# Performance work log

Hardware: AMD Instinct MI355X
Metric: run time of the kernel (lower is better)

Reference implementation:

```python
"""Hybrid decoder block: parallel multi-scale causal pooling mixer and native sparse attention (NSA),
merged by per-channel sigmoid gates (Griffin-style), followed by one output projection.

Inputs: x (BATCH, SEQ, D_MODEL) float32 plus per-layer parameters stacked over DEPTH.
Output: (BATCH, SEQ, D_MODEL) = final RMSNorm of the residual stream.
"""
import jax, jax.numpy as jnp
from jax import lax
import numpy as np

D_MODEL = 2048
BATCH = 1
SEQ = 8192
DEPTH = 1

POOL_WIDTH = D_MODEL // 2
POOL_WINDOWS = (2, 4, 8, 16)
N_POOL_GROUPS = len(POOL_WINDOWS)
POOL_GROUP = POOL_WIDTH // N_POOL_GROUPS
N_Q_HEADS = 16
N_KV_HEADS = 4
GROUP = N_Q_HEADS // N_KV_HEADS
HEAD_DIM = D_MODEL // N_Q_HEADS
NSA_WIDTH = N_Q_HEADS * HEAD_DIM
KV_WIDTH = N_KV_HEADS * HEAD_DIM
CMP_BLOCK = 32
CMP_STRIDE = 16
CMP_HIDDEN = 2 * HEAD_DIM
SEL_BLOCK = 64
N_SEL = 16
WINDOW = 512
Q_BLOCK = 128
ROPE_THETA = 10000.0
EPS = 1e-6
NEG = -1e30
FORCE = 1e6
N_BRANCHES = 2
IN_SPLITS = (POOL_WIDTH, POOL_WIDTH, NSA_WIDTH, KV_WIDTH, KV_WIDTH, KV_WIDTH, KV_WIDTH,
             KV_WIDTH, KV_WIDTH, NSA_WIDTH, 3 * N_Q_HEADS)
D_IN = sum(IN_SPLITS)


def rmsnorm(x, w):
    xf = x.astype(jnp.float32)
    y = xf * lax.rsqrt(jnp.mean(xf * xf, axis=-1, keepdims=True) + EPS)
    return (y * w.astype(jnp.float32)).astype(x.dtype)


def rope(x, pos):
    half = HEAD_DIM // 2
    inv = ROPE_THETA ** (-jnp.arange(half, dtype=jnp.float32) / half)
    ang = pos.astype(jnp.float32)[:, None] * inv[None, :]
    cos = jnp.cos(ang)[None, :, None, :]
    sin = jnp.sin(ang)[None, :, None, :]
    xf = x.astype(jnp.float32)
    x1, x2 = xf[..., :half], xf[..., half:]
    return jnp.concatenate([x1 * cos - x2 * sin, x2 * cos + x1 * sin], axis=-1).astype(x.dtype)


def pool_mixer(u, mix, scale):
    b, s, _ = u.shape
    ug = u.reshape(b, s, N_POOL_GROUPS, POOL_GROUP)
    uf = ug.astype(jnp.float32)
    c = jnp.pad(jnp.cumsum(uf, axis=1), ((0, 0), (1, 0), (0, 0), (0, 0)))
    t = np.arange(s)
    win = np.array(POOL_WINDOWS)
    lo = np.maximum(t[:, None] + 1 - win[None, :], 0)
    cnt = jnp.asarray(np.minimum(t[:, None] + 1, win[None, :]).astype(np.float32))
    c_lo = c[:, lo, np.arange(N_POOL_GROUPS)[None, :]]
    mean = (c[:, 1:] - c_lo) / cnt[None, :, :, None]
    pooled = (mean - uf).astype(u.dtype)
    z = jnp.einsum("bsgc,gcd->bsgd", pooled, mix).reshape(b, s, POOL_WIDTH)
    return z * scale


def compress(kraw, pe, w1, w2):
    s = kraw.shape[1]
    n_cmp = (s - CMP_BLOCK) // CMP_STRIDE + 1
    idx = np.arange(n_cmp)[:, None] * CMP_STRIDE + np.arange(CMP_BLOCK)[None, :]
    kb = kraw[:, idx] + pe[None, None, :, None, :]
    hdn = jax.nn.silu(jnp.einsum("bnlhd,ldf->bnhf", kb, w1))
    return jnp.einsum("bnhf,fe->bnhe", hdn, w2)


def nsa_attention(q, kc, vc, ks, vs, kw, vw, gates):
    b, s = q.shape[0], q.shape[1]
    n_cmp = kc.shape[1]
    n_blk = s // SEL_BLOCK
    n_sel = min(N_SEL, n_blk)
    scale = HEAD_DIM ** -0.5
    cmp_end = jnp.arange(n_cmp) * CMP_STRIDE + CMP_BLOCK - 1
    ratio = SEL_BLOCK // CMP_STRIDE
    sub = CMP_BLOCK // CMP_STRIDE
    sel_idx = (np.arange(n_blk)[:, None, None] * ratio + np.arange(ratio)[None, :, None]
               - np.arange(sub)[None, None, :]).reshape(n_blk, ratio * sub)
    sel_valid = jnp.asarray((sel_idx >= 0) & (sel_idx < n_cmp))
    sel_idx = np.clip(sel_idx, 0, n_cmp - 1)
    ks_blk = ks.reshape(b, n_blk, SEL_BLOCK, N_KV_HEADS, HEAD_DIM).transpose(0, 3, 1, 2, 4)
    vs_blk = vs.reshape(b, n_blk, SEL_BLOCK, N_KV_HEADS, HEAD_DIM).transpose(0, 3, 1, 2, 4)
    kw_pad = jnp.pad(kw, ((0, 0), (WINDOW, 0), (0, 0), (0, 0)))
    vw_pad = jnp.pad(vw, ((0, 0), (WINDOW, 0), (0, 0), (0, 0)))
    gather = jax.vmap(jax.vmap(lambda kt, ix: kt[ix]))
    jblk = jnp.arange(n_blk)

    def block(i):
        s0 = i * Q_BLOCK
        qb = lax.dynamic_slice_in_dim(q, s0, Q_BLOCK, axis=1)
        gb = lax.dynamic_slice_in_dim(gates, s0, Q_BLOCK, axis=1)
        tpos = s0 + jnp.arange(Q_BLOCK)
        sc = jnp.einsum("bqhgd,bnhd->bhgqn", qb, kc, preferred_element_type=jnp.float32) * scale
        cvalid = cmp_end[None, :] <= tpos[:, None]
        p_c = jnp.where(cvalid, jax.nn.softmax(jnp.where(cvalid, sc, NEG), axis=-1), 0.0)
        o_c = jnp.einsum("bhgqn,bnhe->bqhge", p_c.astype(vc.dtype), vc)
        imp_c = p_c.sum(axis=2)
        imp = jnp.where(sel_valid, imp_c[..., sel_idx], 0.0).sum(-1)
        jt = (tpos // SEL_BLOCK)[:, None]
        forced = (jblk[None, :] == 0) | (jblk[None, :] == jt) | (jblk[None, :] == jt - 1)
        imp = jnp.where(forced, FORCE, imp)
        imp = jnp.where(jblk[None, :] > jt, NEG, imp)
        _, top = lax.top_k(imp, n_sel)
        kg = gather(ks_blk, top)
        vg = gather(vs_blk, top)
        kpos = top[..., None] * SEL_BLOCK + jnp.arange(SEL_BLOCK)
        svalid = kpos <= tpos[None, None, :, None, None]
        ss = jnp.einsum("bqhgd,bhqnld->bhgqnl", qb, kg, preferred_element_type=jnp.float32) * scale
        ss = jnp.where(svalid[:, :, None], ss, NEG)
        p_s = jax.nn.softmax(ss.reshape(ss.shape[:4] + (-1,)), axis=-1).reshape(ss.shape)
        o_s = jnp.einsum("bhgqnl,bhqnle->bqhge", p_s.astype(vg.dtype), vg)
        kwb = lax.dynamic_slice_in_dim(kw_pad, s0, WINDOW + Q_BLOCK, axis=1)
        vwb = lax.dynamic_slice_in_dim(vw_pad, s0, WINDOW + Q_BLOCK, axis=1)
        wpos = s0 - WINDOW + jnp.arange(WINDOW + Q_BLOCK)
        diff = tpos[:, None] - wpos[None, :]
        wvalid = (diff >= 0) & (diff < WINDOW) & (wpos[None, :] >= 0)
        sw = jnp.einsum("bqhgd,bkhd->bhgqk", qb, kwb, preferred_element_type=jnp.float32) * scale
        p_w = jax.nn.softmax(jnp.where(wvalid, sw, NEG), axis=-1)
        o_w = jnp.einsum("bhgqk,bkhe->bqhge", p_w.astype(vwb.dtype), vwb)
        return gb[..., 0:1] * o_c + gb[..., 1:2] * o_s + gb[..., 2:3] * o_w

    out = lax.map(block, jnp.arange(s // Q_BLOCK))
    return out.transpose(1, 0, 2, 3, 4, 5).reshape(b, s, NSA_WIDTH)


def setup_inputs(seed: int = 0) -> dict:
    key = jax.random.key(seed)
    ks = jax.random.split(key, 20)
    f32 = jnp.float32
    nrm = lambda k, shape, fan: jax.random.normal(k, shape, f32) * (fan ** -0.5)
    L = DEPTH
    return {
        "x": jax.random.normal(ks[0], (BATCH, SEQ, D_MODEL), f32),
        "norm_w": 1.0 + 0.05 * jax.random.normal(ks[1], (L, D_MODEL), f32),
        "w_in": nrm(ks[2], (L, D_MODEL, D_IN), D_MODEL),
        "pool_mix": nrm(ks[3], (L, N_POOL_GROUPS, POOL_GROUP, POOL_GROUP), POOL_GROUP),
        "pool_scale": 1.0 + 0.1 * jax.random.normal(ks[4], (L, POOL_WIDTH), f32),
        "cmp_pe_k": 0.1 * jax.random.normal(ks[5], (L, CMP_BLOCK, HEAD_DIM), f32),
        "cmp_w1_k": nrm(ks[6], (L, CMP_BLOCK, HEAD_DIM, CMP_HIDDEN), CMP_BLOCK * HEAD_DIM),
        "cmp_w2_k": nrm(ks[7], (L, CMP_HIDDEN, HEAD_DIM), CMP_HIDDEN),
        "cmp_pe_v": 0.1 * jax.random.normal(ks[8], (L, CMP_BLOCK, HEAD_DIM), f32),
        "cmp_w1_v": nrm(ks[9], (L, CMP_BLOCK, HEAD_DIM, CMP_HIDDEN), CMP_BLOCK * HEAD_DIM),
        "cmp_w2_v": nrm(ks[10], (L, CMP_HIDDEN, HEAD_DIM), CMP_HIDDEN),
        "w_pool_out": nrm(ks[11], (L, POOL_WIDTH, D_MODEL), POOL_WIDTH),
        "w_nsa_out": nrm(ks[12], (L, NSA_WIDTH, D_MODEL), NSA_WIDTH),
        "w_merge": nrm(ks[13], (L, D_MODEL, N_BRANCHES * D_MODEL), D_MODEL),
        "b_merge": 0.01 * jax.random.normal(ks[14], (L, N_BRANCHES * D_MODEL), f32),
        "w_out": nrm(ks[15], (L, D_MODEL, D_MODEL), D_MODEL),
        "final_norm_w": 1.0 + 0.05 * jax.random.normal(ks[16], (D_MODEL,), f32),
    }


def reference(x, norm_w, w_in, pool_mix, pool_scale, cmp_pe_k, cmp_w1_k, cmp_w2_k,
              cmp_pe_v, cmp_w1_v, cmp_w2_v, w_pool_out, w_nsa_out, w_merge, b_merge,
              w_out, final_norm_w):
    b, s, _ = x.shape
    pos = jnp.arange(s)
    n_cmp = (s - CMP_BLOCK) // CMP_STRIDE + 1
    cmp_pos = jnp.arange(n_cmp) * CMP_STRIDE + CMP_BLOCK - 1
    split_at = np.cumsum(IN_SPLITS)[:-1].tolist()
    for layer in range(DEPTH):
        h = rmsnorm(x, norm_w[layer])
        proj = h @ w_in[layer]
        (u_pool, g_pool, q, kc_raw, vc_raw, k_sel, v_sel, k_win, v_win,
         g_nsa, g_br) = jnp.split(proj, split_at, axis=-1)
        y_pool = pool_mixer(u_pool, pool_mix[layer], pool_scale[layer]) * jax.nn.silu(g_pool)
        y_a = y_pool @ w_pool_out[layer]
        heads = lambda t, n: t.reshape(b, s, n, HEAD_DIM)
        qh = rope(heads(q, N_Q_HEADS), pos).reshape(b, s, N_KV_HEADS, GROUP, HEAD_DIM)
        kc = rope(compress(heads(kc_raw, N_KV_HEADS), cmp_pe_k[layer], cmp_w1_k[layer],
                           cmp_w2_k[layer]), cmp_pos)
        vc = compress(heads(vc_raw, N_KV_HEADS), cmp_pe_v[layer], cmp_w1_v[layer], cmp_w2_v[layer])
        ksh = rope(heads(k_sel, N_KV_HEADS), pos)
        kwh = rope(heads(k_win, N_KV_HEADS), pos)
        gates = jax.nn.sigmoid(g_br).reshape(b, s, N_KV_HEADS, GROUP, 3)
        o_nsa = nsa_attention(qh, kc, vc, ksh, heads(v_sel, N_KV_HEADS), kwh,
                              heads(v_win, N_KV_HEADS), gates)
        y_b = (o_nsa * jax.nn.silu(g_nsa)) @ w_nsa_out[layer]
        gm = jax.nn.sigmoid(h @ w_merge[layer] + b_merge[layer]).reshape(b, s, N_BRANCHES, D_MODEL)
        merged = gm[:, :, 0] * y_a + gm[:, :, 1] * y_b
        x = x + merged @ w_out[layer]
    return rmsnorm(x, final_norm_w)
```

## Files before the change

### kernel.hip

```cpp
#include <hip/hip_runtime.h>
#include <cstdio>
#include <cstdint>

#define LAS __attribute__((address_space(3)))
#define GAS __attribute__((address_space(1)))
typedef unsigned short bf16_t;
typedef short bf16x8 __attribute__((ext_vector_type(8)));
typedef short s16x4 __attribute__((ext_vector_type(4)));
typedef float f32x4 __attribute__((ext_vector_type(4)));
typedef float f32x16 __attribute__((ext_vector_type(16)));
typedef unsigned u32x4 __attribute__((ext_vector_type(4)));
typedef unsigned u32x2 __attribute__((ext_vector_type(2)));
typedef float f32x2_t __attribute__((ext_vector_type(2)));
typedef __bf16 bf16x2_t __attribute__((ext_vector_type(2)));

#ifndef EXP_QKT2
#define EXP_QKT2 0
#endif
#ifndef DUP_PHASE
#define DUP_PHASE -1
#endif
#ifndef N_LAUNCHES_PER_PHASE
#define N_LAUNCHES_PER_PHASE 0
#endif

constexpr int S = 8192, DM = 2048, NCAT = 13568;
constexpr int HD = 128, NKV = 4, NCMP = 511;
constexpr float EPS = 1e-6f;

constexpr size_t MiB = 1u << 20;
constexpr size_t WS_CTL = 0, CTL_BYTES = 1 * MiB;
constexpr size_t WS_WCAT = 1 * MiB;
constexpr size_t WS_SLAB = WS_WCAT;
constexpr size_t WS_ONSA = WS_WCAT;
constexpr size_t WS_MIXT = 54 * MiB;
constexpr size_t WS_WPOT = 55 * MiB;
constexpr size_t WS_WNOT = 59 * MiB;
constexpr size_t WS_WOT  = 67 * MiB;
constexpr size_t WS_W1KT = 75 * MiB, WS_W1VT = 77 * MiB;
constexpr size_t WS_W2KT = 79 * MiB, WS_W2VT = 79 * MiB + 65536;
constexpr size_t WS_B1P  = 80 * MiB + 262144;
constexpr size_t WS_B1   = 79 * MiB + 131072 + 32768;
constexpr size_t WS_KC   = 79 * MiB + 262144, WS_VC = 79 * MiB + 786432;
constexpr size_t WS_ROPE = 81 * MiB;
constexpr size_t WS_SSQ  = 85 * MiB;
constexpr size_t WS_H    = 86 * MiB;
constexpr size_t WS_U    = 118 * MiB, WS_GP = 134 * MiB;
constexpr size_t WS_YAG  = WS_U;
constexpr size_t WS_Q    = 150 * MiB;
constexpr size_t WS_KCR  = 182 * MiB, WS_VCR = 190 * MiB, WS_KS = 198 * MiB, WS_VS = 206 * MiB, WS_KW = 214 * MiB, WS_VW = 222 * MiB;
constexpr size_t WS_GN   = 230 * MiB;
constexpr size_t WS_GBR  = 262 * MiB;
constexpr size_t WS_END  = 266 * MiB;
constexpr int CW_BAR = 4096;

constexpr int RING_BYTES = 131072;
constexpr int LDSCTL_OFF = RING_BYTES, MISC_OFF = LDSCTL_OFF + 320;
constexpr int LDS_BYTES = 147456;
constexpr int NWAVES = 8;

#define LDS_WAIT() asm volatile("s_waitcnt lgkmcnt(0)" ::: "memory")
#define VM_WAIT() asm volatile("s_waitcnt vmcnt(0)" ::: "memory")

__device__ __forceinline__ unsigned cvtpk(float lo, float hi) { f32x2_t v = {lo, hi}; bf16x2_t b = __builtin_convertvector(v, bf16x2_t); return __builtin_bit_cast(unsigned, b); }
__device__ __forceinline__ float bf2f(unsigned short h) { return __builtin_bit_cast(float, (unsigned)h << 16); }
__device__ __forceinline__ float bflo(unsigned w) { return __builtin_bit_cast(float, w << 16); }
__device__ __forceinline__ float bfhi(unsigned w) { return __builtin_bit_cast(float, w & 0xffff0000u); }
__device__ __forceinline__ float sigmoidf_(float x) { return __builtin_amdgcn_rcpf(1.0f + __expf(-x)); }
__device__ __forceinline__ float siluf_(float x) { return x * __builtin_amdgcn_rcpf(1.0f + __expf(-x)); }
__device__ __forceinline__ int otid() { int t = threadIdx.x; asm volatile("" : "+v"(t)); return t; }
__device__ __forceinline__ unsigned dpp_x1(unsigned v) { return __builtin_amdgcn_update_dpp(0u, v, 0xB1, 0xF, 0xF, false); }
__device__ __forceinline__ unsigned dpp_x2(unsigned v) { return __builtin_amdgcn_update_dpp(0u, v, 0x4E, 0xF, 0xF, false); }
__device__ __forceinline__ unsigned dpp_m8(unsigned v) { return __builtin_amdgcn_update_dpp(0u, v, 0x141, 0xF, 0xF, false); }
__device__ __forceinline__ float dpp_x1f(float v) { return __uint_as_float(dpp_x1(__float_as_uint(v))); }
__device__ __forceinline__ int crow(int r, int hi) { return (r & 3) + 8 * (r >> 2) + 4 * hi; }
__device__ __forceinline__ float wave_sum(float v) {
#pragma unroll
    for (int o = 1; o < 64; o <<= 1) v += __shfl_xor(v, o);
    return v;
}

#define XB_TMO      128
#define XB_XCNT(j)  (256  + 64 * (j))
#define XB_XSUB(j)  (1280 + 64 * (j))
#define XB_XGEN(j)  (2304 + 64 * (j))
#define XB_TOP      3328
#define XB_TOPGEN   3392
#define XCD_BAR_WORDS 3456
#define XB_SPIN_CAP (1u << 18)
__device__ __forceinline__ unsigned xb_ld(unsigned* p)              { return __hip_atomic_load(p, __ATOMIC_RELAXED, __HIP_MEMORY_SCOPE_AGENT); }
__device__ __forceinline__ unsigned xb_add(unsigned* p, unsigned v) { return __hip_atomic_fetch_add(p, v, __ATOMIC_RELAXED, __HIP_MEMORY_SCOPE_AGENT); }
__device__ __forceinline__ unsigned xb_xcc_id() { return (unsigned)__builtin_amdgcn_s_getreg((3 << 11) | 20) & 0xFu; }
#define XB_SPIN(cond, bar) do { unsigned _sp = 0; while (cond) { __builtin_amdgcn_s_sleep(1); \
    if ((++_sp & 255u) == 0u) { if (xb_ld(&(bar)[XB_TMO])) break; if (_sp > XB_SPIN_CAP) { atomicAdd(&(bar)[XB_TMO], 1u); break; } } } } while (0)
struct XcdBarrier { unsigned* bar; unsigned x; volatile LAS unsigned* st; };
__device__ __forceinline__ XcdBarrier xcd_barrier_post(unsigned* bar, volatile LAS unsigned* st) {
    XcdBarrier b; b.bar = bar; b.x = xb_xcc_id(); b.st = st;
// ... 223 lines not shown
#pragma unroll
            for (int b = 0; b < 2; ++b)
#pragma unroll
                for (int m = 0; m < 4; ++m)
#pragma unroll
                    for (int n = 0; n < 2; ++n) acc[a][b][m][n] = (f32x4){0.f, 0.f, 0.f, 0.f};
        cA = nA; cB = nB; kind = 1; PG8_MKOFF(voffA, voffB, g1); hA = hA1; hB = hB1;
        if (wr == 1) PG8_BAR;
    }
    PG8_WAIT_V(0);
    PG8_BAR;
#undef PG8_SA
#undef PG8_SB
#undef PG8_STAGE
#undef PG8_LDA
#undef PG8_LDB
#undef PG8_MMA
#undef PG8_WAIT_V
#undef PG8_WAIT_L
#undef PG8_BAR
#undef PG8_SCHED
#undef PG8_MKOFF
}
}

typedef f32x4 Acc[2][2][4][2];
__device__ __forceinline__ u32x4 pack8(f32x4 a, f32x4 b) { u32x4 w; w.x = cvtpk(a[0], a[1]); w.y = cvtpk(a[2], a[3]); w.z = cvtpk(b[0], b[1]); w.w = cvtpk(b[2], b[3]); return w; }
__device__ __forceinline__ void unpack8(u32x4 w, f32x4& a, f32x4& b) { a = (f32x4){bflo(w.x), bfhi(w.x), bflo(w.y), bfhi(w.y)}; b = (f32x4){bflo(w.z), bfhi(w.z), bflo(w.w), bfhi(w.w)}; }

struct EpiInProj {
    unsigned char* ws; bf16_t* gm; const float* bmerge;
    __device__ __forceinline__ void operator()(const Acc& acc, const pg8::Unit& u, int wr, int wc, int fr, int fq) const {
        const int pn = u.pn;
        bf16_t* dst; int ldc, cb, mode; size_t bjs = 128;
        if (pn < 4)       { dst = (bf16_t*)(ws + WS_U);   ldc = 1024; cb = pn * 256;        mode = 0; }
        else if (pn < 8)  { dst = (bf16_t*)(ws + WS_GP);  ldc = 1024; cb = (pn - 4) * 256;  mode = 1; }
        else if (pn < 16) { dst = (bf16_t*)(ws + WS_Q);   ldc = 2048; cb = (pn - 8) * 256;  mode = 3; }
        else if (pn < 28) { const int k = (pn - 16) >> 1; dst = (bf16_t*)(ws + WS_KCR + (size_t)k * (8 * MiB)); ldc = 512; cb = ((pn - 16) & 1) * 256; mode = (k == 2 || k == 4) ? 3 : 0;
                            if (k < 2) { ldc = 128; cb = 0; bjs = (size_t)S * 128; dst += (size_t)((pn - 16) & 1) * 2 * S * 128; } }
        else if (pn < 36) { dst = (bf16_t*)(ws + WS_GN);  ldc = 2048; cb = (pn - 28) * 256; mode = 1; }
        else if (pn < 52) { dst = gm;                     ldc = 4096; cb = (pn - 36) * 256; mode = 2; }
        else              { dst = (bf16_t*)(ws + WS_GBR); ldc = 256;  cb = 0;               mode = 4; }
        const int row0 = u.pm * 256 + wr * 64 + fr, cl = wc * 32 + 8 * fq, col0 = cb + cl;
        const float* rcos = (const float*)(ws + WS_ROPE); const float* rsin = rcos + (size_t)S * 64;
#pragma unroll
        for (int ai = 0; ai < 2; ++ai)
#pragma unroll
            for (int m = 0; m < 4; ++m) {
                const int row = row0 + ai * 128 + m * 16;
                bf16_t* rowp = dst + (size_t)row * ldc + col0;
                f32x4 cs0, cs1, sn0, sn1;
                if (mode == 3) { const int i0 = (cl & 127) >> 1; cs0 = *(const f32x4*)(rcos + (size_t)row * 64 + i0); sn0 = *(const f32x4*)(rsin + (size_t)row * 64 + i0); }
#pragma unroll
                for (int bj = 0; bj < 2; ++bj) {
                    f32x4 v0 = acc[ai][bj][m][0], v1 = acc[ai][bj][m][1];
                    if (mode == 1) { for (int e = 0; e < 4; ++e) { v0[e] = siluf_(v0[e]); v1[e] = siluf_(v1[e]); } }
                    else if (mode == 2 || mode == 4) { if (mode == 2) { v0 = v0 + *(const f32x4*)(bmerge + col0 + bj * 128); v1 = v1 + *(const f32x4*)(bmerge + col0 + bj * 128 + 4); } for (int e = 0; e < 4; ++e) { v0[e] = sigmoidf_(v0[e]); v1[e] = sigmoidf_(v1[e]); } }
                    else if (mode == 3) {
                        f32x4 o0, o1;
                        o0[0] = v0[0] * cs0[0] - v0[1] * sn0[0]; o0[1] = v0[1] * cs0[0] + v0[0] * sn0[0];
                        o0[2] = v0[2] * cs0[1] - v0[3] * sn0[1]; o0[3] = v0[3] * cs0[1] + v0[2] * sn0[1];
                        o1[0] = v1[0] * cs0[2] - v1[1] * sn0[2]; o1[1] = v1[1] * cs0[2] + v1[0] * sn0[2];
                        o1[2] = v1[2] * cs0[3] - v1[3] * sn0[3]; o1[3] = v1[3] * cs0[3] + v1[2] * sn0[3];
                        v0 = o0; v1 = o1;
                    }
                    *(u32x4*)(rowp + bj * bjs) = pack8(v0, v1);
                }
            }
    }
};
struct EpiYa {
    bf16_t* yag; const bf16_t* gm;
    __device__ __forceinline__ void operator()(const Acc& acc, const pg8::Unit& u, int wr, int wc, int fr, int fq) const {
        const int row0 = u.pm * 256 + wr * 64 + fr, col0 = u.pn * 256 + wc * 32 + 8 * fq;
#pragma unroll
        for (int ai = 0; ai < 2; ++ai)
#pragma unroll
            for (int m = 0; m < 4; ++m) { int ro_ = ai * 128 + m * 16; asm volatile("" : "+v"(ro_)); const size_t r = (size_t)(row0 + ro_);
#pragma unroll
                for (int bj = 0; bj < 2; ++bj) { f32x4 g0, g1; unpack8(*(const u32x4*)(gm + r * 4096 + col0 + bj * 128), g0, g1);
                    *(u32x4*)(yag + r * 2048 + col0 + bj * 128) = pack8(acc[ai][bj][m][0] * g0, acc[ai][bj][m][1] * g1); } }
    }
};
struct EpiYb {
    bf16_t* merged; const bf16_t* yag; const bf16_t* gm;
    __device__ __forceinline__ void operator()(const Acc& acc, const pg8::Unit& u, int wr, int wc, int fr, int fq) const {
        const int row0 = u.pm * 256 + wr * 64 + fr, col0 = u.pn * 256 + wc * 32 + 8 * fq;
#pragma unroll
        for (int ai = 0; ai < 2; ++ai)
#pragma unroll
            for (int m = 0; m < 4; ++m) { int ro_ = ai * 128 + m * 16; asm volatile("" : "+v"(ro_)); const size_t r = (size_t)(row0 + ro_);
#pragma unroll
                for (int bj = 0; bj < 2; ++bj) { f32x4 g0, g1, y0, y1; unpack8(*(const u32x4*)(gm + r * 4096 + 2048 + col0 + bj * 128), g0, g1);
                    unpack8(*(const u32x4*)(yag + r * 2048 + col0 + bj * 128), y0, y1);
                    *(u32x4*)(merged + r * 2048 + col0 + bj * 128) = pack8(y0 + acc[ai][bj][m][0] * g0, y1 + acc[ai][bj][m][1] * g1); } }
    }
};
struct EpiYaYb {
    EpiYa ya; EpiYb yb;
// ... 160 lines not shown
        if (r < I_PO) { transpose_item(a.in[11], 2048, 2048, (bf16_t*)(ws + WS_WPOT), 1024, 0, false, scr, r / 64, r % 64, lane); continue; } r -= I_PO;
        if (r < I_NO) { transpose_item(a.in[12], 2048, 2048, (bf16_t*)(ws + WS_WNOT), 2048, 0, false, scr, r / 64, r % 64, lane); continue; } r -= I_NO;
        transpose_item(a.in[15], 2048, 2048, (bf16_t*)(ws + WS_WOT), 2048, 0, false, scr, r / 64, r % 64, lane);
    }
}

template <int W>
__device__ __forceinline__ void ypool_item(const bf16_t* __restrict__ U, const bf16_t* __restrict__ GP, bf16_t* __restrict__ Y, const float* __restrict__ scale, int c, int t0) {
    u32x4 x[W + 7], gq[8];
#pragma unroll
    for (int k = 0; k < W + 7; ++k) { const int r = t0 - (W - 1) + k; x[k] = r >= 0 ? *(const u32x4*)(U + (size_t)r * 1024 + c) : (u32x4){0u, 0u, 0u, 0u}; }
#pragma unroll
    for (int k = 0; k < 8; ++k) gq[k] = *(const u32x4*)(GP + (size_t)(t0 + k) * 1024 + c);
    const f32x4 sc0 = *(const f32x4*)(scale + c), sc1 = *(const f32x4*)(scale + c + 4);
    f32x4 s0 = {0.f, 0.f, 0.f, 0.f}, s1 = s0, a0, a1;
#pragma unroll
    for (int k = 0; k < W - 1; ++k) { unpack8(x[k], a0, a1); s0 = s0 + a0; s1 = s1 + a1; }
#pragma unroll
    for (int k = 0; k < 8; ++k) { const int t = t0 + k;
        unpack8(x[W - 1 + k], a0, a1); s0 = s0 + a0; s1 = s1 + a1;
        const int cnt = (t + 1 < W) ? t + 1 : W; const float ic = 1.0f / (float)cnt;
        f32x4 g0, g1; unpack8(gq[k], g0, g1);
        *(u32x4*)(Y + (size_t)t * 1024 + c) = pack8((s0 * ic - a0) * sc0 * g0, (s1 * ic - a1) * sc1 * g1);
        f32x4 b0, b1; unpack8(x[k], b0, b1); s0 = s0 - b0; s1 = s1 - b1; }
}
__device__ __forceinline__ void p2_ypool(const Frame& F, unsigned char* ws, const float* __restrict__ scale, int cw, int NCW) {
    const bf16_t* __restrict__ U = (const bf16_t*)(ws + WS_U); const bf16_t* __restrict__ GP = (const bf16_t*)(ws + WS_GP); bf16_t* __restrict__ Y = (bf16_t*)(ws + WS_H + 16 * MiB);
    for (int wi = cw; wi < 4 * 512; wi += NCW) {
        const int g = wi & 3, t0 = ((wi >> 2) * 2 + (F.lane >> 5)) * 8, c = (g * 32 + (F.lane & 31)) * 8;
        if (g == 0) ypool_item<2>(U, GP, Y, scale, c, t0); else if (g == 1) ypool_item<4>(U, GP, Y, scale, c, t0);
        else if (g == 2) ypool_item<8>(U, GP, Y, scale, c, t0); else ypool_item<16>(U, GP, Y, scale, c, t0);
    }
}
__device__ __forceinline__ void p3_compress2(const Frame& F, unsigned char* ws, int cwg, int NCWG) {
    const int tid = F.tid, lane = F.lane, r = lane & 31, hh = lane >> 5, wave = F.wave;
    const float* rcos = (const float*)(ws + WS_ROPE); const float* rsin = rcos + (size_t)S * 64;
    LAS bf16_t* hl = (LAS bf16_t*)F.lds;
    for (int it = cwg; it < 128; it += NCWG) {
        const int which = it >> 6, rt = it & 63;
        { const int row = tid >> 4, f0 = (tid & 15) * 16;
          const float* sl = (const float*)(ws + WS_SLAB) + ((size_t)(which * NSPLIT) * 2048 + rt * 32 + row) * 256 + f0; const float* b1 = (const float*)(ws + WS_B1) + which * 256 + f0;
          f32x4 s[4];
#pragma unroll
          for (int q = 0; q < 4; ++q) s[q] = *(const f32x4*)(b1 + 4 * q);
#pragma unroll
          for (int ks = 0; ks < NSPLIT; ++ks)
#pragma unroll
              for (int q = 0; q < 4; ++q) s[q] = s[q] + *(const f32x4*)(sl + (size_t)ks * 2048 * 256 + 4 * q);
#pragma unroll
          for (int q = 0; q < 4; ++q)
#pragma unroll
              for (int e = 0; e < 4; ++e) s[q][e] = siluf_(s[q][e]);
          *(LAS u32x4*)(hl + row * 264 + f0) = pack8(s[0], s[1]); *(LAS u32x4*)(hl + row * 264 + f0 + 8) = pack8(s[2], s[3]); }
        __syncthreads();
        if (wave < 4) {
            const int ct = wave, row = rt * 32 + r;
            const bf16_t* W2 = (const bf16_t*)(ws + (which ? WS_W2VT : WS_W2KT)) + (size_t)(ct * 32 + r) * 256 + hh * 8;
            f32x16 acc = f32x16{};
#pragma unroll 4
            for (int k = 0; k < 16; ++k) acc = __builtin_amdgcn_mfma_f32_32x32x16_bf16(*(const bf16x8*)(W2 + k * 16), *(const LAS bf16x8*)(hl + r * 264 + k * 16 + hh * 8), acc, 0, 0, 0);
            const int n = row & 511; bf16_t* dst = (bf16_t*)(ws + (which ? WS_VC : WS_KC)) + (size_t)row * 128 + ct * 32 + 4 * hh;
            const int pos = (16 * n + 31) > S - 1 ? S - 1 : 16 * n + 31;
#pragma unroll
            for (int gq = 0; gq < 4; ++gq) {
                float v0 = acc[4 * gq], v1 = acc[4 * gq + 1], v2 = acc[4 * gq + 2], v3 = acc[4 * gq + 3];
                if (which == 0) { const int i = (ct * 32 + 8 * gq + 4 * hh) >> 1; const float c0 = rcos[(size_t)pos * 64 + i], s0 = rsin[(size_t)pos * 64 + i], c1 = rcos[(size_t)pos * 64 + i + 1], s1 = rsin[(size_t)pos * 64 + i + 1];
// ... 157 lines not shown
                      LADD(imp + 2 * k, (unsigned)(a_ * 67108864.f + 0.5f)); LADD(imp + 2 * k + 1, (unsigned)(e_ * 67108864.f + 0.5f)); }
                    { const float e_ = p1[4 * k + 3], a_ = 2.f * (p1[4 * k] + p1[4 * k + 1] + p1[4 * k + 2]) + e_;
                      LADD(imp + 8 + 2 * k, (unsigned)(a_ * 67108864.f + 0.5f)); LADD(imp + 8 + 2 * k + 1, (unsigned)(e_ * 67108864.f + 0.5f)); } } }
            pack_p(p0, p1, pa0, pa1, pa2, pa3); }
        else { const float pmax = rowmax32(p0, p1); float mn, alpha;
            if (__builtin_expect(__all((pmax - m_reg) * SCALE <= THR), 1)) { mn = m_reg; alpha = 1.f; }
            else { mn = fmaxf(m_reg, pmax); alpha = __builtin_amdgcn_exp2f((m_reg - mn) * C2); m_reg = mn; }
            const float mnL = -mn * C2;
#pragma unroll
            for (int r = 0; r < 16; ++r) { p0[r] = __builtin_amdgcn_exp2f(fmaf(p0[r], C2, mnL)); p1[r] = __builtin_amdgcn_exp2f(fmaf(p1[r], C2, mnL)); }
            l_reg = l_reg * alpha + rowsum32(p0, p1);
            pack_p(p0, p1, pa0, pa1, pa2, pa3);
            if (__any(alpha < 1.f)) { if (hi == 0) al_l[r32] = alpha; asm volatile("s_waitcnt lgkmcnt(0)" ::: "memory");
#pragma unroll
                for (int d_ = 0; d_ < 4; ++d_)
#pragma unroll
                    for (int r = 0; r < 16; ++r) o[d_][r] *= al_l[crow(r, hi)]; } }
        if (HASV && !late) { SBAR(); pv_tile(o, vb0 + vof, pa0, pa1, pa2, pa3, vfe); }
        const int kn = kof ^ SHM_K, vn = (vof == 2 * SHM_V) ? 0 : vof + SHM_V;
        if (idx + 1 < NT) { SWRITE(kn, vn); }
        __syncthreads();
        vprev = vof; kof = kn; vof = vn;
    }
    if (HASV) { if (late) { SBAR(); VF8 vf; pv_read0(vf, vb0 + vprev); pv_tile(o, vb0 + vprev, pa0, pa1, pa2, pa3, vf); } __syncthreads(); }
    st.m = m_reg; st.l = l_reg;
#undef SLOAD
#undef SWRITE
#undef st_k0
#undef st_k1
#undef st_v0
#undef st_v1
}

template <int MODE>
__device__ __forceinline__ void branch_out(LAS unsigned char* lds, const f32x16* o, float rowscale, bf16_t* onsa_w, const bf16_t* gn_w) {
    const int tid = otid(), wid = __builtin_amdgcn_readfirstlane(tid >> 6), lane = tid & 63, r32 = lane & 31, hi = lane >> 5;
    LAS float* li_l = (LAS float*)(lds + L_WS) + wid * 64;
    if (hi == 0) li_l[r32] = rowscale; asm volatile("s_waitcnt lgkmcnt(0)" ::: "memory");
    LAS unsigned* stg = (LAS unsigned*)(lds + wid * 8192);
#pragma unroll
    for (int r = 0; r < 16; ++r) { const int orow = crow(r, hi); const float sc = li_l[orow];
#pragma unroll
        for (int d0 = 0; d0 < 4; ++d0) { const float v = o[d0][r] * sc; const float vn = dpp_x1f(v);
            if ((r32 & 1) == 0) stg[orow * 64 + d0 * 16 + (r32 >> 1)] = cvtpk(v, vn); } }
    asm volatile("s_waitcnt lgkmcnt(0)" ::: "memory");
    u32x4 val[8], prev[8], gq[8];
#pragma unroll
    for (int i = 0; i < 8; ++i) val[i] = *(const LAS u32x4*)(stg + (i * 4 + (lane >> 4)) * 64 + (lane & 15) * 4);
    int rb = lane >> 4; asm volatile("" : "+v"(rb));
    bf16_t* gp_ = onsa_w + (size_t)rb * 2048 + (lane & 15) * 8; const bf16_t* gg_ = gn_w + (size_t)rb * 2048 + (lane & 15) * 8;
    if (MODE >= 1) {
#pragma unroll
        for (int i = 0; i < 8; ++i) prev[i] = *(const u32x4*)(gp_ + (size_t)i * 4 * 2048); }
    if (MODE == 2) {
#pragma unroll
        for (int i = 0; i < 8; ++i) gq[i] = *(const u32x4*)(gg_ + (size_t)i * 4 * 2048); }
#pragma unroll
    for (int i = 0; i < 8; ++i) { u32x4 w = val[i];
        if (MODE >= 1) { f32x4 a0, a1, b0, b1; unpack8(val[i], a0, a1); unpack8(prev[i], b0, b1); a0 = a0 + b0; a1 = a1 + b1;
            if (MODE == 2) { f32x4 g0, g1; unpack8(gq[i], g0, g1); a0 = a0 * g0; a1 = a1 * g1; }
            w = pack8(a0, a1); }
        *(u32x4*)(gp_ + (size_t)i * 4 * 2048) = w; }
    __syncthreads();
}

__device__ __forceinline__ void attn_unit(LAS unsigned char* lds, unsigned char* ws, int h, int Tq) {
    const int tid = otid(), wid = __builtin_amdgcn_readfirstlane(tid >> 6), lane = tid & 63, r32 = lane & 31, hi = lane >> 5;
    const int g = wid >> 1, tl = (wid & 1) * 32 + r32, t = Tq * 64 + tl, hq = 4 * h + g;
    const bf16_t* Q = (const bf16_t*)(ws + WS_Q); const bf16_t* GBR = (const bf16_t*)(ws + WS_GBR);
    bf16_t* onsa_w = (bf16_t*)(ws + WS_ONSA) + (size_t)(Tq * 64 + (wid & 1) * 32) * 2048 + hq * 128; const bf16_t* gn_w = (const bf16_t*)(ws + WS_GN) + (size_t)(Tq * 64 + (wid & 1) * 32) * 2048 + hq * 128;
    bf16x8 qr[8];
#pragma unroll
    for (int d0 = 0; d0 < 8; ++d0) qr[d0] = *(const bf16x8*)(Q + (size_t)t * 2048 + hq * 128 + d0 * 16 + hi * 8);
    const float g_c = bf2f(GBR[(size_t)t * 256 + hq * 3 + 0]), g_s = bf2f(GBR[(size_t)t * 256 + hq * 3 + 1]), g_w = bf2f(GBR[(size_t)t * 256 + hq * 3 + 2]);
    const bool big = Tq >= 16;
    LAS unsigned* IMP = (LAS unsigned*)(lds + L_IMP);
    if (big) { for (int i = tid; i < 64 * IMP_LD; i += 512) IMP[i] = 0u; }
    const u32x4 nosel = {0u, 0u, 0u, 0u};
    f32x16 o[4]; Stage sg;
    {
        const bf16_t* Kc = (const bf16_t*)(ws + WS_KC) + (size_t)h * 512 * 128; const bf16_t* Vc = (const bf16_t*)(ws + WS_VC) + (size_t)h * 512 * 128;
        const int ntc = ((4 * Tq + 2) >> 6) + 1;
        RowState stc{-1e30f, 0.f};
        stage_load(sg, Kc, Vc, 128, 0, false);
        attn_pass<M_C1>(lds, Kc, Vc, 128, 0, ntc, qr, t, Tq, nosel, stc, 0.f, o, false, sg);
        stage_load(sg, Kc, Vc, 128, 0, true);
        const float invl = stc.l > 0.f ? 1.0f / stc.l : 0.f;
#pragma unroll
        for (int d = 0; d < 4; ++d) o[d] = f32x16{};
        attn_pass<M_C2>(lds, Kc, Vc, 128, 0, ntc, qr, t, Tq, nosel, stc, invl, o, big, sg);
        stage_load(sg, (const bf16_t*)(ws + WS_KS) + h * 128, (const bf16_t*)(ws + WS_VS) + h * 128, 512, 0, true);
        branch_out<0>(lds, o, g_c, onsa_w, gn_w);
    }
    {
        LAS unsigned short* SELM = (LAS unsigned short*)(lds + L_SELM);
        int tok = tid >> 3, sub = tid & 7; asm volatile("" : "+v"(tok), "+v"(sub));
        unsigned bits = 0u;
        if (big) {
            unsigned kv[16];
#pragma unroll
            for (int e = 0; e < 16; ++e) { const int j = sub * 16 + e; const unsigned v = IMP[tok * IMP_LD + j]; kv[e] = (j >= 1 && j <= Tq - 2) ? v + 1u : 0u; }
            for (int round = 0; round < 13; ++round) {
                unsigned bv = kv[0]; int bj = 0;
#pragma unroll
                for (int e = 1; e < 16; ++e) { const bool gt = kv[e] > bv; bv = gt ? kv[e] : bv; bj = gt ? e : bj; }
                bj += sub * 16;
#pragma unroll
                for (int st_ = 0; st_ < 3; ++st_) { const unsigned ov = st_ == 0 ? dpp_x1(bv) : st_ == 1 ? dpp_x2(bv) : dpp_m8(bv); const int oj = (int)(st_ == 0 ? dpp_x1((unsigned)bj) : st_ == 1 ? dpp_x2((unsigned)bj) : dpp_m8((unsigned)bj));
                    const bool take = (ov > bv) || (ov == bv && oj < bj); bv = take ? ov : bv; bj = take ? oj : bj; }
                const int we = (bv != 0u && (bj >> 4) == sub) ? (bj & 15) : -1;
#pragma unroll
                for (int e = 0; e < 16; ++e) { const bool hit = (we == e); bits |= hit ? (1u << e) : 0u; kv[e] = hit ? 0u : kv[e]; }
            }
#pragma unroll
            for (int e = 0; e < 16; ++e) { const int j = sub * 16 + e; if (j == 0 || j == Tq - 1 || j == Tq) bits |= 1u << e; }
        } else {
#pragma unroll
            for (int e = 0; e < 16; ++e) { const int j = sub * 16 + e; if (j <= Tq) bits |= 1u << e; }
        }
        SELM[tok * 8 + sub] = (unsigned short)bits;
        __syncthreads();
    }
    const u32x4 sel = *(const LAS u32x4*)(lds + L_SELM + tl * 16);
    {
        RowState sts{-1e30f, 0.f};
#pragma unroll
        for (int d = 0; d < 4; ++d) o[d] = f32x16{};
        attn_pass<M_S>(lds, (const bf16_t*)(ws + WS_KS) + h * 128, (const bf16_t*)(ws + WS_VS) + h * 128, 512, 0, Tq + 1, qr, t, Tq, sel, sts, 0.f, o, false, sg);
        stage_load(sg, (const bf16_t*)(ws + WS_KW) + h * 128, (const bf16_t*)(ws + WS_VW) + h * 128, 512, Tq >= 8 ? Tq - 8 : 0, true);
        branch_out<1>(lds, o, sts.l > 0.f ? g_s / sts.l : 0.f, onsa_w, gn_w);
    }
    {
        RowState stw{-1e30f, 0.f};
#pragma unroll
        for (int d = 0; d < 4; ++d) o[d] = f32x16{};
        attn_pass<M_W>(lds, (const bf16_t*)(ws + WS_KW) + h * 128, (const bf16_t*)(ws + WS_VW) + h * 128, 512, Tq >= 8 ? Tq - 8 : 0, Tq + 1, qr, t, Tq, sel, stw, 0.f, o, false, sg);
        branch_out<2>(lds, o, stw.l > 0.f ? g_w / stw.l : 0.f, onsa_w, gn_w);
    }
}
#undef KSWZ
#undef SBAR
}

constexpr int NPHASE = 8;
__global__ void __launch_bounds__(NWAVES * 64, 2) mega_fwd(Args args) {
    extern __shared__ __attribute__((aligned(16))) unsigned char lds[];
    Frame F;
    F.lds = (LAS unsigned char*)lds;
    F.tid = threadIdx.x; F.lane = F.tid & 63; F.wave = __builtin_amdgcn_readfirstlane(F.tid >> 6);
    F.G = gridDim.x; { const int bx = blockIdx.x; F.vcu = (F.G % 8 == 0) ? (bx % 8) * (F.G / 8) + bx / 8 : bx; }
    volatile LAS unsigned* MISC = (volatile LAS unsigned*)(F.lds + MISC_OFF);
    unsigned char* ws = args.ws;
    for (int u = F.tid; u < (LDS_BYTES - LDSCTL_OFF) / 4; u += NWAVES * 64) ((LAS unsigned*)(F.lds + LDSCTL_OFF))[u] = 0u;
    __syncthreads();
    XcdBarrier bar; bar.bar = (unsigned*)(ws + WS_CTL) + CW_BAR; bar.x = 0; bar.st = nullptr;
#if !N_LAUNCHES_PER_PHASE
    bar = xcd_barrier_post((unsigned*)(ws + WS_CTL) + CW_BAR, MISC + 8);
#endif
    const int lo = args.ph_lo, hi = args.ph_hi;
#define IN(k) (lo <= (k) && (k) < hi && (F.tid = otid(), F.lane = F.tid & 63, true))
#define SEAM(k) do { if (IN(k) && IN((k) + 1)) xcd_barrier(bar); } while (0)
    bf16_t* const GM = (bf16_t*)args.out;

    for (int rep_ = 0; rep_ < (DUP_PHASE == 0 ? 2 : 1); ++rep_) if (IN(0)) { if (rep_) xcd_barrier(bar); p0_prologue(F, args); } SEAM(0);
    for (int rep_ = 0; rep_ < (DUP_PHASE == 1 ? 2 : 1); ++rep_) if (IN(1)) { if (rep_) xcd_barrier(bar);
        pg8::Gemm g{(const bf16_t*)(ws + WS_H), (const bf16_t*)(ws + WS_WCAT), 2048, 2048, 2048};
        pg8::StaticOrder So; So.init(S, NCAT, F.G, (int)blockIdx.x);
        EpiInProj E{ws, GM, args.in[14]};
        pg8::AddrAffine AD{(size_t)256 * 2048 * 2, (size_t)256 * 2048 * 2};
        pg8::gemm_phase<EpiInProj, true>(F.lds, g, So, E, AD);
        { const int nun = (So.nwg + F.G - 1) / F.G, full = So.nwg - (nun - 1) * F.G;
          const int base = full < F.G ? full : 0; if ((int)blockIdx.x >= base) p1_late_weights(F, args, ((int)blockIdx.x - base) * NWAVES + F.wave, (F.G - base) * NWAVES); }
    } SEAM(1);
    for (int rep_ = 0; rep_ < (DUP_PHASE == 2 ? 2 : 1); ++rep_) if (IN(2)) { if (rep_) xcd_barrier(bar);
        pg8::Gemm g{(const bf16_t*)(ws + WS_KCR), (const bf16_t*)(ws + WS_W1KT), 2048, 4096, 4096 / NSPLIT};
        pg8::StaticOrder So; So.init(16 * 256, NSPLIT * 256, F.G, (int)blockIdx.x);
        EpiSlab E{(float*)(ws + WS_SLAB)};
        pg8::AddrCmp AD{(4096 / NSPLIT) / 64};
        pg8::gemm_phase<EpiSlab, false>(F.lds, g, So, E, AD);
        { const int base = F.G > So.nwg ? So.nwg : 0; if ((int)blockIdx.x >= base) p2_ypool(F, ws, args.in[4], ((int)blockIdx.x - base) * NWAVES + F.wave, (F.G - base) * NWAVES); }
        if (blockIdx.x == F.G - 1) { const float* b1p = (const float*)(ws + WS_B1P); float* b1 = (float*)(ws + WS_B1); const int t = F.tid; float s = 0.f;
            for (int c = 0; c < 64; ++c) s += b1p[((t >> 8) * 64 + c) * 256 + (t & 255)];
            b1[t] = s; }
    } SEAM(2);
    for (int rep_ = 0; rep_ < (DUP_PHASE == 3 ? 2 : 1); ++rep_) if (IN(3)) { if (rep_) xcd_barrier(bar);
        p3_compress2(F, ws, (int)blockIdx.x, F.G);
    } SEAM(3);
    for (int rep_ = 0; rep_ < (DUP_PHASE == 5 ? 2 : 1); ++rep_) if (IN(5)) { if (rep_) xcd_barrier(bar);
        for (int p = F.vcu; p < 256; p += F.G) {
#pragma unroll 1
            for (int i = 0; i < 2; ++i) { const int h = p >> 6, x = p & 63; nsa::attn_unit(F.lds, ws, h, i ? x : 127 - x); } }
    } SEAM(5);
    for (int rep_ = 0; rep_ < (DUP_PHASE == 6 ? 2 : 1); ++rep_) if (IN(6)) { if (rep_) xcd_barrier(bar);
        pg8::Gemm ga{(const bf16_t*)(ws + WS_H + 16 * MiB), (const bf16_t*)(ws + WS_WPOT), 1024, 1024, 1024};
        pg8::Gemm gb{(const bf16_t*)(ws + WS_ONSA), (const bf16_t*)(ws + WS_WNOT), 2048, 2048, 2048};
        pg8::StaticOrder So; So.init(S, 2048, F.G, (int)blockIdx.x);
        EpiYaYb E{EpiYa{(bf16_t*)(ws + WS_YAG), GM}, EpiYb{(bf16_t*)(ws + WS_H), (const bf16_t*)(ws + WS_YAG), GM}};
        pg8::gemm_phase2<EpiYaYb>(F.lds, ga, gb, So, E);
    } SEAM(6);
    for (int rep_ = 0; rep_ < (DUP_PHASE == 7 ? 2 : 1); ++rep_) if (IN(7)) { if (rep_) xcd_barrier(bar);
        pg8::Gemm g{(const bf16_t*)(ws + WS_H), (const bf16_t*)(ws + WS_WOT), 2048, 2048, 2048}; pg8::AddrAffine AD{(size_t)256 * 2048 * 2, (size_t)256 * 2048 * 2};
        pg8::StaticOrder So; So.init(S, 2048, F.G, (int)blockIdx.x);
        EpiOut E{args.out, args.in[0], (float*)(ws + WS_SSQ), args.in[16], (unsigned*)(ws + WS_CTL), F.lds};
        pg8::gemm_phase<EpiOut, true>(F.lds, g, So, E, AD);
    }
#undef IN
#undef SEAM
}

extern "C" void kernel_launch(void* const* d_in, const int* in_sizes, int n_in, void* d_out, int out_size, void* d_ws, size_t ws_size, hipStream_t stream) {
    static int grid = 0;
    if (grid == 0) {
        if (n_in != 17 || in_sizes[0] != S * DM || out_size != S * DM || ws_size < WS_END) { fprintf(stderr, "kernel_launch: unexpected shapes (n_in %d, in0 %d, out %d, ws %zu); nothing launched\n", n_in, n_in > 0 ? in_sizes[0] : -1, out_size, ws_size); grid = -1; return; }
// ... 19 lines not shown
```

Baseline: 1.085 ms.

## Run selected and sliding-window attention branches in FP8 with MX-scaled MFMA

The in-projection epilogue now also writes FP8 copies of Q and of the selected and window K/V. A new phase-2 task transposes the FP8 V into an MFMA-friendly layout. The selected and window attention passes switch to a new FP8 path using the 32x32x64 f8f6f4 scaled MFMA, and the softmax probabilities are also packed to FP8. This halves K/V bytes and doubles MFMA throughput for two of the three attention branches, at the cost of reduced precision. It also adds an extra transpose pass and conditional rescaling with a lazy-max threshold.

```diff
diff --git a/kernel.hip b/kernel.hip
--- a/kernel.hip
+++ b/kernel.hip
@@ -51,7 +51,11 @@
 constexpr size_t WS_KCR  = 182 * MiB, WS_VCR = 190 * MiB, WS_KS = 198 * MiB, WS_VS = 206 * MiB, WS_KW = 214 * MiB, WS_VW = 222 * MiB;
 constexpr size_t WS_GN   = 230 * MiB;
 constexpr size_t WS_GBR  = 262 * MiB;
-constexpr size_t WS_END  = 266 * MiB;
+constexpr size_t WS_K8S = 198 * MiB, WS_K8W = 202 * MiB;
+constexpr size_t WS_V8S = 206 * MiB, WS_V8W = 210 * MiB;
+constexpr size_t WS_V8TS = 214 * MiB, WS_V8TW = 218 * MiB;
+constexpr size_t WS_Q8   = 266 * MiB;
+constexpr size_t WS_END  = 282 * MiB;
 constexpr int CW_BAR = 4096;
 
 constexpr int RING_BYTES = 131072;
@@ -63,6 +67,7 @@
 #define VM_WAIT() asm volatile("s_waitcnt vmcnt(0)" ::: "memory")
 
 __device__ __forceinline__ unsigned cvtpk(float lo, float hi) { f32x2_t v = {lo, hi}; bf16x2_t b = __builtin_convertvector(v, bf16x2_t); return __builtin_bit_cast(unsigned, b); }
+__device__ __forceinline__ unsigned cvt4_fp8(float a, float b, float c, float d) { int w = __builtin_amdgcn_cvt_pk_fp8_f32(a, b, 0, false); return (unsigned)__builtin_amdgcn_cvt_pk_fp8_f32(c, d, w, true); }
 __device__ __forceinline__ float bf2f(unsigned short h) { return __builtin_bit_cast(float, (unsigned)h << 16); }
 __device__ __forceinline__ float bflo(unsigned w) { return __builtin_bit_cast(float, w << 16); }
 __device__ __forceinline__ float bfhi(unsigned w) { return __builtin_bit_cast(float, w & 0xffff0000u); }
@@ -352,12 +357,13 @@
     unsigned char* ws; bf16_t* gm; const float* bmerge;
     __device__ __forceinline__ void operator()(const Acc& acc, const pg8::Unit& u, int wr, int wc, int fr, int fq) const {
         const int pn = u.pn;
-        bf16_t* dst; int ldc, cb, mode; size_t bjs = 128;
+        bf16_t* dst; int ldc, cb, mode; size_t bjs = 128; unsigned char* dst8 = nullptr;
         if (pn < 4)       { dst = (bf16_t*)(ws + WS_U);   ldc = 1024; cb = pn * 256;        mode = 0; }
         else if (pn < 8)  { dst = (bf16_t*)(ws + WS_GP);  ldc = 1024; cb = (pn - 4) * 256;  mode = 1; }
-        else if (pn < 16) { dst = (bf16_t*)(ws + WS_Q);   ldc = 2048; cb = (pn - 8) * 256;  mode = 3; }
+        else if (pn < 16) { dst = (bf16_t*)(ws + WS_Q);   ldc = 2048; cb = (pn - 8) * 256;  mode = 3; dst8 = ws + WS_Q8; }
         else if (pn < 28) { const int k = (pn - 16) >> 1; dst = (bf16_t*)(ws + WS_KCR + (size_t)k * (8 * MiB)); ldc = 512; cb = ((pn - 16) & 1) * 256; mode = (k == 2 || k == 4) ? 3 : 0;
-                            if (k < 2) { ldc = 128; cb = 0; bjs = (size_t)S * 128; dst += (size_t)((pn - 16) & 1) * 2 * S * 128; } }
+                            if (k < 2) { ldc = 128; cb = 0; bjs = (size_t)S * 128; dst += (size_t)((pn - 16) & 1) * 2 * S * 128; }
+                            else { dst8 = ws + (k == 2 ? WS_K8S : k == 3 ? WS_V8S : k == 4 ? WS_K8W : WS_V8W); dst = nullptr; } }
         else if (pn < 36) { dst = (bf16_t*)(ws + WS_GN);  ldc = 2048; cb = (pn - 28) * 256; mode = 1; }
         else if (pn < 52) { dst = gm;                     ldc = 4096; cb = (pn - 36) * 256; mode = 2; }
         else              { dst = (bf16_t*)(ws + WS_GBR); ldc = 256;  cb = 0;               mode = 4; }
@@ -384,7 +390,8 @@
                         o1[2] = v1[2] * cs0[3] - v1[3] * sn0[3]; o1[3] = v1[3] * cs0[3] + v1[2] * sn0[3];
                         v0 = o0; v1 = o1;
                     }
-                    *(u32x4*)(rowp + bj * bjs) = pack8(v0, v1);
+                    if (dst) *(u32x4*)(rowp + bj * bjs) = pack8(v0, v1);
+                    if (dst8) { u32x2 w8; w8.x = cvt4_fp8(v0[0], v0[1], v0[2], v0[3]); w8.y = cvt4_fp8(v1[0], v1[1], v1[2], v1[3]); *(u32x2*)(dst8 + (size_t)row * ldc + col0 + bj * 128) = w8; }
                 }
             }
     }
@@ -611,6 +618,29 @@
         else if (g == 2) ypool_item<8>(U, GP, Y, scale, c, t0); else ypool_item<16>(U, GP, Y, scale, c, t0);
     }
 }
+__device__ __forceinline__ void p2_vt8(const Frame& F, unsigned char* ws, int cw, int NCW) {
+    const int lane = F.lane;
+    for (int it = cw; it < 1024; it += NCW) {
+        const int which = it >> 9, h = (it >> 7) & 3, j = it & 127;
+        const unsigned char* V8 = ws + (which ? WS_V8W : WS_V8S) + (size_t)(64 * j) * 512 + h * 128 + 2 * lane;
+        unsigned char* T = ws + (which ? WS_V8TW : WS_V8TS) + (size_t)(h * 128 + j) * 8192 + (size_t)(2 * lane) * 64;
+#pragma unroll
+        for (int hb = 0; hb < 2; ++hb) {
+            unsigned short e[32];
+#pragma unroll
+            for (int jj = 0; jj < 32; ++jj) { const int key = jj < 16 ? crow(jj, hb) : 32 + crow(jj - 16, hb); e[jj] = *(const unsigned short*)(V8 + (size_t)key * 512); }
+            u32x4 a0, a1, b0, b1;
+#pragma unroll
+            for (int q = 0; q < 4; ++q) {
+                a0[q] = (unsigned)(e[4*q] & 0xff) | ((unsigned)(e[4*q+1] & 0xff) << 8) | ((unsigned)(e[4*q+2] & 0xff) << 16) | ((unsigned)(e[4*q+3] & 0xff) << 24);
+                a1[q] = (unsigned)(e[16+4*q] & 0xff) | ((unsigned)(e[16+4*q+1] & 0xff) << 8) | ((unsigned)(e[16+4*q+2] & 0xff) << 16) | ((unsigned)(e[16+4*q+3] & 0xff) << 24);
+                b0[q] = (unsigned)(e[4*q] >> 8) | ((unsigned)(e[4*q+1] >> 8) << 8) | ((unsigned)(e[4*q+2] >> 8) << 16) | ((unsigned)(e[4*q+3] >> 8) << 24);
+                b1[q] = (unsigned)(e[16+4*q] >> 8) | ((unsigned)(e[16+4*q+1] >> 8) << 8) | ((unsigned)(e[16+4*q+2] >> 8) << 16) | ((unsigned)(e[16+4*q+3] >> 8) << 24); }
+            *(u32x4*)(T + hb * 32) = a0; *(u32x4*)(T + hb * 32 + 16) = a1; *(u32x4*)(T + 64 + hb * 32) = b0; *(u32x4*)(T + 64 + hb * 32 + 16) = b1;
+        }
+    }
+}
+
 __device__ __forceinline__ void p3_compress2(const Frame& F, unsigned char* ws, int cwg, int NCWG) {
     const int tid = F.tid, lane = F.lane, r = lane & 31, hh = lane >> 5, wave = F.wave;
     const float* rcos = (const float*)(ws + WS_ROPE); const float* rsin = rcos + (size_t)S * 64;
@@ -834,6 +864,79 @@
 #undef st_v1
 }
 
+typedef int v8i __attribute__((ext_vector_type(8)));
+struct Stage8 { u32x4 k, v; };
+constexpr int SHM8 = 8192;
+constexpr float THR8 = 0.5f;
+__device__ __forceinline__ f32x16 mfma8(v8i a, v8i b, f32x16 c) { return __builtin_amdgcn_mfma_scale_f32_32x32x64_f8f6f4(a, b, c, 0, 0, 0, 0x7F7F7F7F, 0, 0x7F7F7F7F); }
+__device__ __forceinline__ int k8_off(int key, int c) { return key * 128 + ((c ^ ((key >> 1) & 7)) << 4); }
+__device__ __forceinline__ int v8_off(int d, int c) { return d * 64 + ((c ^ ((d >> 2) & 3)) << 4); }
+__device__ __forceinline__ void stage_load8(Stage8& sg, const unsigned char* K8h, const unsigned char* V8Th, int j) {
+    const int tid = otid();
+    sg.k = *(const u32x4*)(K8h + (size_t)(64 * j + (tid >> 3)) * 512 + (tid & 7) * 16); sg.v = *(const u32x4*)(V8Th + (size_t)j * 8192 + tid * 16);
+}
+__device__ __forceinline__ v8i ld_v8i(const LAS unsigned char* a, const LAS unsigned char* b) { const u32x4 x = *(const LAS u32x4*)a, y = *(const LAS u32x4*)b; return (v8i){(int)x.x, (int)x.y, (int)x.z, (int)x.w, (int)y.x, (int)y.y, (int)y.z, (int)y.w}; }
+template <int MODE>
+__device__ __forceinline__ void attn_pass8(LAS unsigned char* lds, const unsigned char* K8h, const unsigned char* V8Th, int j_lo, int j_hi, const v8i* qf, int t, int Tq, const u32x4 sel,
+                                           RowState& st, f32x16* o, Stage8& sg) {
+    const int tid = otid(), wid = __builtin_amdgcn_readfirstlane(tid >> 6), lane = tid & 63, r32 = lane & 31, hi = lane >> 5;
+    LAS unsigned char* V_lds = lds + L_V; LAS unsigned char* K_lds = lds + L_K;
+    LAS float* wsf = (LAS float*)(lds + L_WS) + wid * 64; LAS float* al_l = wsf + 32;
+    const int kws = k8_off(tid >> 3, tid & 7), vws = v8_off(tid >> 2, tid & 3);
+    const int NT = j_hi - j_lo;
+    float m_reg = st.m, l_reg = st.l;
+#define SLOAD8(j) stage_load8(sg, K8h, V8Th, (j))
+#define SWRITE8(kof, vof) do { *(LAS u32x4*)(K_lds + (kof) + kws) = sg.k; *(LAS u32x4*)(V_lds + (vof) + vws) = sg.v; } while (0)
+    const bool late = wid >= 4;
+    v8i pa;
+    SWRITE8(0, 0);
+    __syncthreads();
+    int kof = 0, vof = 0, vprev = 0;
+#define PV8(vo) do { const LAS unsigned char* vb_ = V_lds + (vo);                                                                      \
+        _Pragma("unroll") for (int d0 = 0; d0 < 4; ++d0) { const int d_ = d0 * 32 + r32;                                               \
+            o[d0] = mfma8(pa, ld_v8i(vb_ + v8_off(d_, 2 * hi), vb_ + v8_off(d_, 2 * hi + 1)), o[d0]); } } while (0)
+    for (int idx = 0; idx < NT; ++idx) {
+        const int j = j_lo + idx, kb = j * 64;
+        if (idx + 1 < NT) SLOAD8(j + 1);
+        if (late && idx > 0) { SBAR(); PV8(vprev); SBAR(); }
+        f32x16 p0 = f32x16{}, p1 = f32x16{};
+        { const LAS unsigned char* kb_ = K_lds + kof;
+#pragma unroll
+          for (int ks = 0; ks < 2; ++ks) {
+              p0 = mfma8(ld_v8i(kb_ + k8_off(r32, 4 * ks + 2 * hi), kb_ + k8_off(r32, 4 * ks + 2 * hi + 1)), qf[ks], p0);
+              p1 = mfma8(ld_v8i(kb_ + k8_off(32 + r32, 4 * ks + 2 * hi), kb_ + k8_off(32 + r32, 4 * ks + 2 * hi + 1)), qf[ks], p1); } }
+        if (MODE == M_S) { if (j == Tq) mask_range(p0, p1, kb + 4 * hi, (unsigned)(t + 1));
+                           else { const unsigned w_ = (j >> 5) == 0 ? sel.x : (j >> 5) == 1 ? sel.y : (j >> 5) == 2 ? sel.z : sel.w; mask_row(p0, p1, ((w_ >> (j & 31)) & 1u) != 0u); } }
+        else { if (j == Tq || j + 8 <= Tq) mask_range(p0, p1, kb + 4 * hi - (t - 511), 512u); }
+        { const float pmax = rowmax32(p0, p1); float mn, alpha;
+          if (__builtin_expect(__all((pmax - m_reg) * SCALE <= THR8), 1)) { mn = m_reg; alpha = 1.f; }
+          else { mn = fmaxf(m_reg, pmax); alpha = __builtin_amdgcn_exp2f((m_reg - mn) * C2); m_reg = mn; }
+          const float mnL = 8.0f - mn * C2;
+#pragma unroll
+          for (int r = 0; r < 16; ++r) { p0[r] = __builtin_amdgcn_exp2f(fmaf(p0[r], C2, mnL)); p1[r] = __builtin_amdgcn_exp2f(fmaf(p1[r], C2, mnL)); }
+          l_reg = l_reg * alpha + rowsum32(p0, p1);
+          if (late && idx > 0) { }
+#pragma unroll
+          for (int q = 0; q < 4; ++q) { pa[q] = (int)cvt4_fp8(p0[4 * q], p0[4 * q + 1], p0[4 * q + 2], p0[4 * q + 3]); pa[4 + q] = (int)cvt4_fp8(p1[4 * q], p1[4 * q + 1], p1[4 * q + 2], p1[4 * q + 3]); }
+          if (__any(alpha < 1.f)) { if (hi == 0) al_l[r32] = alpha; asm volatile("s_waitcnt lgkmcnt(0)" ::: "memory");
+#pragma unroll
+              for (int d_ = 0; d_ < 4; ++d_)
+#pragma unroll
+                  for (int r = 0; r < 16; ++r) o[d_][r] *= al_l[crow(r, hi)]; } }
+        if (!late) { SBAR(); PV8(vof); }
+        const int kn = kof ^ SHM8, vn = (vof == 2 * SHM8) ? 0 : vof + SHM8;
+        if (idx + 1 < NT) { SWRITE8(kn, vn); }
+        __syncthreads();
+        vprev = vof; kof = kn; vof = vn;
+    }
+    if (late) { SBAR(); PV8(vprev); }
+    __syncthreads();
+    st.m = m_reg; st.l = l_reg;
+#undef PV8
+#undef SLOAD8
+#undef SWRITE8
+}
+
 template <int MODE>
 __device__ __forceinline__ void branch_out(LAS unsigned char* lds, const f32x16* o, float rowscale, bf16_t* onsa_w, const bf16_t* gn_w) {
     const int tid = otid(), wid = __builtin_amdgcn_readfirstlane(tid >> 6), lane = tid & 63, r32 = lane & 31, hi = lane >> 5;
@@ -891,7 +994,6 @@
 #pragma unroll
         for (int d = 0; d < 4; ++d) o[d] = f32x16{};
         attn_pass<M_C2>(lds, Kc, Vc, 128, 0, ntc, qr, t, Tq, nosel, stc, invl, o, big, sg);
-        stage_load(sg, (const bf16_t*)(ws + WS_KS) + h * 128, (const bf16_t*)(ws + WS_VS) + h * 128, 512, 0, true);
         branch_out<0>(lds, o, g_c, onsa_w, gn_w);
     }
     {
@@ -924,19 +1026,27 @@
         __syncthreads();
     }
     const u32x4 sel = *(const LAS u32x4*)(lds + L_SELM + tl * 16);
+    v8i qf[2];
+    { const unsigned char* q8 = ws + WS_Q8 + (size_t)t * 2048 + hq * 128 + 32 * hi;
+#pragma unroll
+      for (int ks = 0; ks < 2; ++ks) { const u32x4 x = *(const u32x4*)(q8 + 64 * ks), y = *(const u32x4*)(q8 + 64 * ks + 16); qf[ks] = (v8i){(int)x.x, (int)x.y, (int)x.z, (int)x.w, (int)y.x, (int)y.y, (int)y.z, (int)y.w}; } }
+    const unsigned char* K8S = ws + WS_K8S + h * 128; const unsigned char* V8TS = ws + WS_V8TS + (size_t)h * 128 * 8192;
+    const unsigned char* K8W = ws + WS_K8W + h * 128; const unsigned char* V8TW = ws + WS_V8TW + (size_t)h * 128 * 8192;
+    Stage8 s8;
     {
         RowState sts{-1e30f, 0.f};
 #pragma unroll
         for (int d = 0; d < 4; ++d) o[d] = f32x16{};
-        attn_pass<M_S>(lds, (const bf16_t*)(ws + WS_KS) + h * 128, (const bf16_t*)(ws + WS_VS) + h * 128, 512, 0, Tq + 1, qr, t, Tq, sel, sts, 0.f, o, false, sg);
-        stage_load(sg, (const bf16_t*)(ws + WS_KW) + h * 128, (const bf16_t*)(ws + WS_VW) + h * 128, 512, Tq >= 8 ? Tq - 8 : 0, true);
+        stage_load8(s8, K8S, V8TS, 0);
+        attn_pass8<M_S>(lds, K8S, V8TS, 0, Tq + 1, qf, t, Tq, sel, sts, o, s8);
+        stage_load8(s8, K8W, V8TW, Tq >= 8 ? Tq - 8 : 0);
         branch_out<1>(lds, o, sts.l > 0.f ? g_s / sts.l : 0.f, onsa_w, gn_w);
     }
     {
         RowState stw{-1e30f, 0.f};
 #pragma unroll
         for (int d = 0; d < 4; ++d) o[d] = f32x16{};
-        attn_pass<M_W>(lds, (const bf16_t*)(ws + WS_KW) + h * 128, (const bf16_t*)(ws + WS_VW) + h * 128, 512, Tq >= 8 ? Tq - 8 : 0, Tq + 1, qr, t, Tq, sel, stw, 0.f, o, false, sg);
+        attn_pass8<M_W>(lds, K8W, V8TW, Tq >= 8 ? Tq - 8 : 0, Tq + 1, qf, t, Tq, sel, stw, o, s8);
         branch_out<2>(lds, o, stw.l > 0.f ? g_w / stw.l : 0.f, onsa_w, gn_w);
     }
 }
@@ -980,7 +1090,7 @@
         EpiSlab E{(float*)(ws + WS_SLAB)};
         pg8::AddrCmp AD{(4096 / NSPLIT) / 64};
         pg8::gemm_phase<EpiSlab, false>(F.lds, g, So, E, AD);
-        { const int base = F.G > So.nwg ? So.nwg : 0; if ((int)blockIdx.x >= base) p2_ypool(F, ws, args.in[4], ((int)blockIdx.x - base) * NWAVES + F.wave, (F.G - base) * NWAVES); }
+        { const int base = F.G > So.nwg ? So.nwg : 0; if ((int)blockIdx.x >= base) { p2_ypool(F, ws, args.in[4], ((int)blockIdx.x - base) * NWAVES + F.wave, (F.G - base) * NWAVES); p2_vt8(F, ws, ((int)blockIdx.x - base) * NWAVES + F.wave, (F.G - base) * NWAVES); } }
         if (blockIdx.x == F.G - 1) { const float* b1p = (const float*)(ws + WS_B1P); float* b1 = (float*)(ws + WS_B1); const int t = F.tid; float s = 0.f;
             for (int c = 0; c < 64; ++c) s += b1p[((t >> 8) * 64 + c) * 256 + (t & 255)];
             b1[t] = s; }
```

New measurement: 1.037 ms. 4.5% less time.
